# Kernel tuning notes

Measured on AMD Instinct MI355X. Metric: run time of the kernel, lower is better.

The kernel has to match this reference:

```python
"""One inference step of a 2-layer YOCO-style hybrid decoder: layer 0 is a Hawk/Griffin RG-LRU recurrent block,
layer 1 is a stick-breaking attention block that reads one K/V computed once from the residual stream after
the last RG-LRU layer. Every layer is a single gated mixer sub-layer with sandwich RMSNorm:
    x <- x + RMSNorm_post(mixer(RMSNorm_pre(x)))

Inputs:
  x_prompt   (BATCH, SEQ, D_MODEL)           new sequences, positions 0..SEQ-1
  x_sample   (DEC_BATCH, DEC_SEQ, D_MODEL)   new tokens at positions PAST_LEN..PAST_LEN+DEC_SEQ-1
  cache_k    (N_PHYS_PAGES, PAGE_SIZE, KV_HEADS, HEAD_DIM)  paged shared K pool
  cache_v    (N_PHYS_PAGES, PAGE_SIZE, KV_HEADS, HEAD_DIM)  paged shared V pool
  state_conv (DEC_BATCH, N_A_LAYERS, CONV_W-1, D_RNN)       last conv input rows per RG-LRU layer
  state_h    (DEC_BATCH, N_A_LAYERS, D_RNN)                 RG-LRU hidden state per RG-LRU layer
  page_table (DEC_BATCH, N_PAGES) int32, N_PAGES = PAST_LEN // PAGE_SIZE
  weights (see setup_inputs)

Output tuple:
  (y_prompt        (BATCH, SEQ, D_MODEL),
   y_sample        (DEC_BATCH, DEC_SEQ, D_MODEL),
   state_conv_prompt (BATCH, N_A_LAYERS, CONV_W-1, D_RNN),
   state_h_prompt    (BATCH, N_A_LAYERS, D_RNN),
   cache_k_prompt    (BATCH, SEQ, KV_HEADS, HEAD_DIM),
   cache_v_prompt    (BATCH, SEQ, KV_HEADS, HEAD_DIM),
   state_conv_sample (DEC_BATCH, N_A_LAYERS, CONV_W-1, D_RNN),
   state_h_sample    (DEC_BATCH, N_A_LAYERS, D_RNN),
   cache_k_sample    (DEC_BATCH, DEC_SEQ, KV_HEADS, HEAD_DIM),
   cache_v_sample    (DEC_BATCH, DEC_SEQ, KV_HEADS, HEAD_DIM))
"""
import math
import jax, jax.numpy as jnp
from jax import lax

D_MODEL = 2048
BATCH = 2
SEQ = 4096
DEPTH = 2
DEC_BATCH = 32
DEC_SEQ = 4
PAST_LEN = 8192
PAGE_SIZE = 128

N_A_LAYERS = DEPTH // 2
N_B_LAYERS = DEPTH - N_A_LAYERS
D_RNN = (D_MODEL * 5) // 4
LRU_BLOCK = 256
N_LRU_BLOCKS = D_RNN // LRU_BLOCK
CONV_W = 4
LRU_C = 8.0
HEAD_DIM = 128
N_HEADS = D_MODEL // HEAD_DIM
KV_HEADS = 4
GROUP = N_HEADS // KV_HEADS
ATT_WIDTH = N_HEADS * HEAD_DIM
KV_WIDTH = KV_HEADS * HEAD_DIM
Q_BLOCK = 128
LOGIT_BIAS_INIT = -8.0
EPS = 1e-6


def rms_norm(x, g):
    xf = x.astype(jnp.float32)
    y = xf * lax.rsqrt(jnp.mean(xf * xf, axis=-1, keepdims=True) + EPS)
    return (y * g.astype(jnp.float32)).astype(x.dtype)


def rglru_mixer(u, conv_buf, h0, w_in, conv_w, conv_b, w_r, b_r, w_i, b_i, lam, w_out):
    """u (B,T,D); conv_buf (B,CONV_W-1,D_RNN); h0 (B,D_RNN). Returns out (B,T,D), new buf, final h."""
    B, T, _ = u.shape
    proj = u @ w_in
    xr, gate = proj[..., :D_RNN], proj[..., D_RNN:]
    xpad = jnp.concatenate([conv_buf.astype(xr.dtype), xr], axis=1)
    xc = conv_b + xpad[:, 0:T] * conv_w[0]
    for k in range(1, CONV_W):
        xc = xc + xpad[:, k:k + T] * conv_w[k]
    new_buf = xpad[:, T:]
    xb = xc.reshape(B, T, N_LRU_BLOCKS, LRU_BLOCK)
    r = jax.nn.sigmoid(jnp.einsum('btnc,ncd->btnd', xb, w_r).reshape(B, T, D_RNN) + b_r)
    i = jax.nn.sigmoid(jnp.einsum('btnc,ncd->btnd', xb, w_i).reshape(B, T, D_RNN) + b_i)
    log_a = -LRU_C * r.astype(jnp.float32) * jax.nn.softplus(-lam.astype(jnp.float32))
    a = jnp.exp(log_a)
    b = jnp.sqrt(-jnp.expm1(2.0 * log_a)) * (i * xc).astype(jnp.float32)

    def step(h, ab):
        a_t, b_t = ab
        h = a_t * h + b_t
        return h, h

    h_last, hs = lax.scan(step, h0.astype(jnp.float32),
                          (jnp.swapaxes(a, 0, 1), jnp.swapaxes(b, 0, 1)))
    y = jnp.swapaxes(hs, 0, 1).astype(u.dtype) * jax.nn.silu(gate)
    return y @ w_out, new_buf, h_last


def stick_breaking_block(qb, qpos, k, v, kpos, bias):
    """qb (B,QB,KV,G,dh); qpos (QB,); k,v (B,S,KV,dh); kpos (S,); bias (KV,G). Strictly causal stick-breaking."""
    z = jnp.einsum('bqkgd,bskd->bkgqs', qb, k).astype(jnp.float32) / math.sqrt(HEAD_DIM)
    z = z + bias.astype(jnp.float32)[None, :, :, None, None]
    mask = kpos[None, :] < qpos[:, None]
    log_keep = jnp.where(mask, jax.nn.log_sigmoid(-z), 0.0)
    suffix = lax.cumsum(log_keep, axis=4, reverse=True) - log_keep
    attn = jnp.where(mask, jnp.exp(jax.nn.log_sigmoid(z) + suffix), 0.0)
    o = jnp.einsum('bkgqs,bskd->bqkgd', attn.astype(v.dtype), v)
    return o.reshape(qb.shape[0], qb.shape[1], ATT_WIDTH)


def stick_breaking_mixer(u, k, v, q_pos, k_pos, w_in, bias, w_out):
    """u (B,T,D); shared k,v (B,S,KV,dh). Query-side projection, logit bias and SiLU gate are per layer."""
    B, T, _ = u.shape
    proj = u @ w_in
    q, gate = proj[..., :ATT_WIDTH], proj[..., ATT_WIDTH:]
    qb_len = min(Q_BLOCK, T)
    n_blk = T // qb_len
    qs = q.reshape(B, n_blk, qb_len, KV_HEADS, GROUP, HEAD_DIM).transpose(1, 0, 2, 3, 4, 5)
    ps = q_pos.reshape(n_blk, qb_len)
    bias_g = bias.reshape(KV_HEADS, GROUP)
    o = lax.map(lambda a: stick_breaking_block(a[0], a[1], k, v, k_pos, bias_g), (qs, ps))
    o = jnp.swapaxes(o, 0, 1).reshape(B, T, ATT_WIDTH)
    return (o * jax.nn.silu(gate)) @ w_out


def run_group(x, conv_state, h_state, past_k, past_v, g_pre, g_post, a_w_in, a_conv_w, a_conv_b,
              a_w_r, a_b_r, a_w_i, a_b_i, a_lambda, a_w_out, kv_norm, w_k, w_v, b_w_in, b_logit, b_w_out):
    B, T, _ = x.shape
    P = past_k.shape[1]
    q_pos = P + jnp.arange(T, dtype=jnp.int32)
    k_pos = jnp.arange(P + T, dtype=jnp.int32)
    new_bufs, new_hs = [], []
    k_new = v_new = k_all = v_all = None
    for layer in range(DEPTH):
        u = rms_norm(x, g_pre[layer])
        if layer < N_A_LAYERS:
            out, buf, hl = rglru_mixer(u, conv_state[:, layer], h_state[:, layer], a_w_in[layer],
                                       a_conv_w[layer], a_conv_b[layer], a_w_r[layer], a_b_r[layer],
                                       a_w_i[layer], a_b_i[layer], a_lambda[layer], a_w_out[layer])
            new_bufs.append(buf)
            new_hs.append(hl)
        else:
            j = layer - N_A_LAYERS
            out = stick_breaking_mixer(u, k_all, v_all, q_pos, k_pos, b_w_in[j], b_logit[j], b_w_out[j])
        x = x + rms_norm(out, g_post[layer])
        if layer == N_A_LAYERS - 1:
            s = rms_norm(x, kv_norm)
            k_new = (s @ w_k).reshape(B, T, KV_HEADS, HEAD_DIM)
            v_new = (s @ w_v).reshape(B, T, KV_HEADS, HEAD_DIM)
            k_all = jnp.concatenate([past_k.astype(k_new.dtype), k_new], axis=1)
            v_all = jnp.concatenate([past_v.astype(v_new.dtype), v_new], axis=1)
    return x, jnp.stack(new_bufs, axis=1), jnp.stack(new_hs, axis=1), k_new, v_new


def setup_inputs(seed: int = 0) -> dict:
    key = jax.random.key(seed)
    ks = jax.random.split(key, 24)
    f32 = jnp.float32
    n_pages = PAST_LEN // PAGE_SIZE
    n_used = DEC_BATCH * n_pages
    n_phys = n_used + max(1, n_used // 4)
    nrm = lambda k, shape, s: jax.random.normal(k, shape, f32) * s
    x_prompt = nrm(ks[0], (BATCH, SEQ, D_MODEL), 1.0)
    x_sample = nrm(ks[1], (DEC_BATCH, DEC_SEQ, D_MODEL), 1.0)
    cache_k = nrm(ks[2], (n_phys, PAGE_SIZE, KV_HEADS, HEAD_DIM), 1.0)
    cache_v = nrm(ks[3], (n_phys, PAGE_SIZE, KV_HEADS, HEAD_DIM), 1.0)
    state_conv = nrm(ks[4], (DEC_BATCH, N_A_LAYERS, CONV_W - 1, D_RNN), 1.0)
    state_h = nrm(ks[5], (DEC_BATCH, N_A_LAYERS, D_RNN), 0.5)
    page_table = jax.random.permutation(ks[6], n_phys)[:n_used].astype(jnp.int32).reshape(DEC_BATCH, n_pages)
    g_pre = 1.0 + nrm(ks[7], (DEPTH, D_MODEL), 0.05)
    g_post = 1.0 + nrm(ks[8], (DEPTH, D_MODEL), 0.05)
    a_w_in = nrm(ks[9], (N_A_LAYERS, D_MODEL, 2 * D_RNN), D_MODEL ** -0.5)
    a_conv_w = nrm(ks[10], (N_A_LAYERS, CONV_W, D_RNN), CONV_W ** -0.5)
    a_conv_b = nrm(ks[11], (N_A_LAYERS, D_RNN), 0.01)
    a_w_r = nrm(ks[12], (N_A_LAYERS, N_LRU_BLOCKS, LRU_BLOCK, LRU_BLOCK), LRU_BLOCK ** -0.5)
    a_b_r = nrm(ks[13], (N_A_LAYERS, D_RNN), 0.01)
    a_w_i = nrm(ks[14], (N_A_LAYERS, N_LRU_BLOCKS, LRU_BLOCK, LRU_BLOCK), LRU_BLOCK ** -0.5)
    a_b_i = nrm(ks[15], (N_A_LAYERS, D_RNN), 0.01)
    a_c = jax.random.uniform(ks[16], (N_A_LAYERS, D_RNN), f32, minval=0.9, maxval=0.999)
    a_base = a_c ** (1.0 / LRU_C)
    a_lambda = jnp.log(a_base) - jnp.log1p(-a_base)
    a_w_out = nrm(ks[17], (N_A_LAYERS, D_RNN, D_MODEL), D_RNN ** -0.5)
    kv_norm = 1.0 + nrm(ks[18], (D_MODEL,), 0.05)
    w_k = nrm(ks[19], (D_MODEL, KV_WIDTH), D_MODEL ** -0.5)
    w_v = nrm(ks[20], (D_MODEL, KV_WIDTH), D_MODEL ** -0.5)
    b_w_in = nrm(ks[21], (N_B_LAYERS, D_MODEL, 2 * ATT_WIDTH), D_MODEL ** -0.5)
    b_logit = LOGIT_BIAS_INIT + nrm(ks[23], (N_B_LAYERS, N_HEADS), 0.1)
    b_w_out = nrm(ks[22], (N_B_LAYERS, ATT_WIDTH, D_MODEL), ATT_WIDTH ** -0.5)
    return {"x_prompt": x_prompt, "x_sample": x_sample, "cache_k": cache_k, "cache_v": cache_v,
            "state_conv": state_conv, "state_h": state_h, "page_table": page_table,
            "g_pre": g_pre, "g_post": g_post, "a_w_in": a_w_in, "a_conv_w": a_conv_w,
            "a_conv_b": a_conv_b, "a_w_r": a_w_r, "a_b_r": a_b_r, "a_w_i": a_w_i, "a_b_i": a_b_i,
            "a_lambda": a_lambda, "a_w_out": a_w_out, "kv_norm": kv_norm, "w_k": w_k, "w_v": w_v,
            "b_w_in": b_w_in, "b_logit": b_logit, "b_w_out": b_w_out}


def reference(x_prompt, x_sample, cache_k, cache_v, state_conv, state_h, page_table, g_pre, g_post,
              a_w_in, a_conv_w, a_conv_b, a_w_r, a_b_r, a_w_i, a_b_i, a_lambda, a_w_out, kv_norm,
              w_k, w_v, b_w_in, b_logit, b_w_out):
    weights = (g_pre, g_post, a_w_in, a_conv_w, a_conv_b, a_w_r, a_b_r, a_w_i, a_b_i, a_lambda,
               a_w_out, kv_norm, w_k, w_v, b_w_in, b_logit, b_w_out)
    Bp = x_prompt.shape[0]
    zero_conv = jnp.zeros((Bp, N_A_LAYERS, CONV_W - 1, D_RNN), x_prompt.dtype)
    zero_h = jnp.zeros((Bp, N_A_LAYERS, D_RNN), jnp.float32)
    empty_kv = jnp.zeros((Bp, 0, KV_HEADS, HEAD_DIM), x_prompt.dtype)
    y_prompt, conv_p, h_p, k_p, v_p = run_group(x_prompt, zero_conv, zero_h, empty_kv, empty_kv, *weights)
    Bs, n_pages = page_table.shape
    past_k = cache_k[page_table].reshape(Bs, n_pages * PAGE_SIZE, KV_HEADS, HEAD_DIM)
    past_v = cache_v[page_table].reshape(Bs, n_pages * PAGE_SIZE, KV_HEADS, HEAD_DIM)
    y_sample, conv_s, h_s, k_s, v_s = run_group(x_sample, state_conv, state_h, past_k, past_v, *weights)
    return (y_prompt, y_sample, conv_p, h_p, k_p, v_p, conv_s, h_s, k_s, v_s)
```

## Files before the change

### kernel.hip

```cpp
#include <hip/hip_runtime.h>
#include <cstdio>
#include <cstdint>

#ifndef MK_N_LAUNCHES
#define MK_N_LAUNCHES 1
#endif

namespace pg8 {
#define PG8_LAS __attribute__((address_space(3)))
typedef unsigned short bf16_t;
typedef short bf16x8 __attribute__((ext_vector_type(8)));
typedef float f32x4 __attribute__((ext_vector_type(4)));
typedef unsigned u32x4 __attribute__((ext_vector_type(4)));
typedef unsigned u32x2 __attribute__((ext_vector_type(2)));
constexpr int BM = 256, BK = 64, HALF = 128, HTB = HALF * BK * 2, STAGE_BYTES = 8 * HTB, NXCD = 8, WGM = 8;

__host__ __device__ __forceinline__ int lds_byte(int r, int c) { const int st = (r >> 4) * 2 + (c >> 5), rr = r & 15, cc = c & 31, ob = rr * 64 + cc * 2; return st * 1024 + (ob ^ (((ob >> 9) & 1) << 5)); }
__host__ __device__ __forceinline__ void stage_rc(int b, int& R, int& C) { const int st = b / 1024, sb = b % 1024, swz = sb ^ (((sb >> 9) & 1) << 5); R = (st >> 1) * 16 + swz / 64; C = (st & 1) * 32 + (swz % 64) / 2; }
__host__ __device__ __forceinline__ int perm32(int rho) { const int n = rho >> 4, i = rho & 15; return 8 * (i >> 2) + 4 * n + (i & 3); }

struct Unit { int pm, pn, nt, aux; const char* a; const char* b; };
struct Gemm { int lda, ldb; };

struct Order {
// ... 701 lines not shown
    auto loadv = [&](int blk) { const size_t tb = tokbase(blk);
#pragma unroll
        for (int j = 0; j < 8; ++j) { const int key = (j < 4) ? 4 * kq + j : 16 + 4 * kq + (j - 4); const f32x4* vp = (const f32x4*)(CV + ((tb + key) * 4 + kvh) * HD + 4 * n);
            vr[0][j] = *(vp); vr[1][j] = *(vp + 16); } };
    f32x4 z[2]; bf16x8 pb;
    auto qk_part = [&]() {
#pragma unroll
        for (int h = 0; h < 2; ++h)
#pragma unroll
            for (int sl = 0; sl < 4; ++sl) { const f32x4 a = kr[h][sl][0], b = kr[h][sl][1]; LAS unsigned char* kw = kl + (16 * h + 4 * sl + kq) * 272 + 8 * n;
                *(LAS v2u*)kw = (v2u){pk2(a[0], a[1]), pk2(a[2], a[3])}; *(LAS v2u*)(kw + 128) = (v2u){pk2(b[0], b[1]), pk2(b[2], b[3])}; }
#pragma unroll
        for (int h = 0; h < 2; ++h) { z[h] = (f32x4){bias2, bias2, bias2, bias2};
#pragma unroll
            for (int sl = 0; sl < 4; ++sl) { const bf16x8 kf = *(const LAS bf16x8*)(kl + (16 * h + n) * 272 + 64 * sl + 16 * kq);
                z[h] = __builtin_amdgcn_mfma_f32_16x16x32_bf16(kf, qf[sl], z[h], 0, 0, 0); } } };
    auto sb_part = [&]() {
        float L[8];
#pragma unroll
        for (int r = 0; r < 4; ++r) { L[r] = lg2(1.0f + ex2(z[0][r])); L[4 + r] = lg2(1.0f + ex2(z[1][r])); }
        v4u lw; lw.x = pk2(L[0], L[1]); lw.y = pk2(L[2], L[3]); lw.z = pk2(L[4], L[5]); lw.w = pk2(L[6], L[7]);
        const bf16x8 lb = __builtin_bit_cast(bf16x8, lw);
        f32x4 cA = z[0] + R, cB = z[1] + R, tot = (f32x4){0.f, 0.f, 0.f, 0.f};
        cA = __builtin_amdgcn_mfma_f32_16x16x32_bf16(tA, lb, cA, 0, 0, 0);
        cB = __builtin_amdgcn_mfma_f32_16x16x32_bf16(tB, lb, cB, 0, 0, 0);
        tot = __builtin_amdgcn_mfma_f32_16x16x32_bf16(tN, lb, tot, 0, 0, 0);
        v4u pw; pw.x = pk2(ex2(cA[0]), ex2(cA[1])); pw.y = pk2(ex2(cA[2]), ex2(cA[3])); pw.z = pk2(ex2(cB[0]), ex2(cB[1])); pw.w = pk2(ex2(cB[2]), ex2(cB[3]));
        pb = __builtin_bit_cast(bf16x8, pw);
        R += tot[0]; };
    auto pv_part = [&]() {
#pragma unroll
        for (int hf = 0; hf < 2; ++hf)
#pragma unroll
            for (int i = 0; i < 4; ++i) { v4u w; w.x = pk2(vr[hf][0][i], vr[hf][1][i]); w.y = pk2(vr[hf][2][i], vr[hf][3][i]); w.z = pk2(vr[hf][4][i], vr[hf][5][i]); w.w = pk2(vr[hf][6][i], vr[hf][7][i]);
                o[hf][i] = __builtin_amdgcn_mfma_f32_16x16x32_bf16(__builtin_bit_cast(bf16x8, w), pb, o[hf][i], 0, 0, 0); } };
    loadk(15); loadv(15);
    for (int blk = 15; blk >= 1; --blk) {
        qk_part(); __builtin_amdgcn_sched_barrier(0);
        loadk(blk - 1); __builtin_amdgcn_sched_barrier(0);
        sb_part(); pv_part(); __builtin_amdgcn_sched_barrier(0);
        loadv(blk - 1); __builtin_amdgcn_sched_barrier(0);
    }
    qk_part(); sb_part(); pv_part();
    float* po = PO + ((size_t)wu * 16 + n) * HD;
#pragma unroll
    for (int hf = 0; hf < 2; ++hf)
#pragma unroll
        for (int r = 0; r < 4; ++r) *(f32x4*)(po + 64 * hf + 16 * kq + 4 * r) = (f32x4){o[hf][0][r], o[hf][1][r], o[hf][2][r], o[hf][3][r]};
    if (kq == 0) LT[wu * 16 + n] = R;
}

__device__ __forceinline__ void s_combine(int pair, const float* out, const bf16* QB, const bf16* G2, const float* blogit, const float* PO, const float* LT, bf16* AO) {
    const int t = threadIdx.x, n = t >> 5, d = 4 * (t & 31);
    const int sb = pair >> 2, kvh = pair & 3, itok = n >> 2, head = kvh * 4 + (n & 3), mrow = MPROMPT + sb * 4 + itok;
    const size_t qoff = (size_t)mrow * DM + head * HD + d;
    const v2u qw = *(const v2u*)(QB + qoff);
    const float q4[4] = {bflo(qw.x), bfhi(qw.x), bflo(qw.y), bfhi(qw.y)};
    const float bias2 = blogit[head] * LOG2E;
    float R = 0.f; f32x4 O = (f32x4){0.f, 0.f, 0.f, 0.f};
#pragma unroll
    for (int j = 3; j >= 0; --j) {
        const f32x4 k4 = *(const f32x4*)(out + O_KS + (size_t)(sb * 4 + j) * KVW + kvh * HD + d);
        float part = (q4[0] * k4[0] + q4[1] * k4[1]) + (q4[2] * k4[2] + q4[3] * k4[3]);
#pragma unroll
        for (int s = 1; s < 32; s <<= 1) part += __shfl_xor(part, s);
        if (j < itok) { const float z = part + bias2, L = lg2(1.0f + ex2(z)); R -= L; const float P = ex2(z + R);
            const f32x4 v4 = *(const f32x4*)(out + O_VS + (size_t)(sb * 4 + j) * KVW + kvh * HD + d); O += v4 * P; }
    }
    for (int c = 15; c >= 0; --c) { const float w = ex2(R); const f32x4 po = *(const f32x4*)(PO + ((size_t)(pair * 16 + c) * 16 + n) * HD + d); O += po * w; R += LT[(pair * 16 + c) * 16 + n]; }
    const v2u gw = *(const v2u*)(G2 + qoff);
    v2u w; w.x = pk2(O[0] * bflo(gw.x), O[1] * bfhi(gw.x)); w.y = pk2(O[2] * bflo(gw.y), O[3] * bfhi(gw.y));
    *(v2u*)(AO + qoff) = w;
}
}

struct Args { const float* in[24]; float* out; unsigned char* ws; int ph_lo, ph_hi, li, mode; };
__global__ void __launch_bounds__(NWAVES * 64, 2) yoco_fwd(Args args) {
    extern __shared__ __attribute__((aligned(16))) unsigned char lds_raw[];
    LAS unsigned char* lds = (LAS unsigned char*)lds_raw;
    volatile LAS unsigned* MISC = (volatile LAS unsigned*)(lds + MISC_OFF);
    const int tid0 = threadIdx.x;
    const int G = gridDim.x; const int bx = blockIdx.x; const int vcu = (G % 8 == 0) ? (bx % 8) * (G / 8) + bx / 8 : bx;
    unsigned char* ws = args.ws; float* out = args.out;
    gu32* ctl = (gu32*)(ws + WS_CTL);
    const float* x_prompt = args.in[0]; const float* x_sample = args.in[1]; const float* cache_k = args.in[2]; const float* cache_v = args.in[3];
    const float* state_conv = args.in[4]; const float* state_h = args.in[5]; const int* page_table = (const int*)args.in[6];
    const float* g_pre = args.in[7]; const float* g_post = args.in[8]; const float* a_w_in = args.in[9]; const float* a_conv_w = args.in[10]; const float* a_conv_b = args.in[11];
    const float* a_w_r = args.in[12]; const float* a_b_r = args.in[13]; const float* a_w_i = args.in[14]; const float* a_b_i = args.in[15]; const float* a_lambda = args.in[16];
    const float* a_w_out = args.in[17]; const float* kv_norm = args.in[18]; const float* w_k = args.in[19]; const float* w_v = args.in[20]; const float* b_w_in = args.in[21];
    const float* b_logit = args.in[22]; const float* b_w_out = args.in[23];
    bf16* W1T = (bf16*)(ws + WS_W1T); bf16* WGT = (bf16*)(ws + WS_WGT); bf16* W3T = (bf16*)(ws + WS_W3T); bf16* W4T = (bf16*)(ws + WS_W4T); bf16* W5T = (bf16*)(ws + WS_W5T);
    float* CL = (float*)(ws + WS_CL); float* SA = (float*)(ws + WS_SA); float* SB = (float*)(ws + WS_SB); float* LT = (float*)(ws + WS_LT); float* PO = (float*)(ws + WS_PO); float* XB = (float*)(ws + WS_XB); float* SQ2 = (float*)(ws + WS_SQ2);
    bf16* XN = (bf16*)(ws + WS_XN); bf16* XR = (bf16*)(ws + WS_XR); bf16* GT = (bf16*)(ws + WS_GT); bf16* XC = (bf16*)(ws + WS_XC); bf16* Y = (bf16*)(ws + WS_Y);
    unsigned* AB = (unsigned*)(ws + WS_AL); bf16* OUTB = (bf16*)(ws + WS_OUT); float* OUTS = (float*)(ws + WS_OUTS); bf16* X1B = (bf16*)(ws + WS_X1);
    bf16* KB = (bf16*)(ws + WS_KB); bf16* VT = (bf16*)(ws + WS_VT); bf16* QB = (bf16*)(ws + WS_QB); bf16* G2 = (bf16*)(ws + WS_G2); bf16* AO = (bf16*)(ws + WS_AO);

    for (int u = tid0; u < (LDS_BYTES - LDSCTL_OFF) / 4; u += NWAVES * 64) ((LAS unsigned*)(lds + LDSCTL_OFF))[u] = 0u;
    __syncthreads();
    const int lo = args.ph_lo, hi = args.ph_hi;
    XcdBarrier bar; bar.bar = (unsigned*)(ctl + CW_BAR) + args.li * XCD_BAR_WORDS; bar.x = 0; bar.st = nullptr;
    if (hi - lo > 1) bar = xcd_barrier_post((unsigned*)(ctl + CW_BAR) + args.li * XCD_BAR_WORDS, MISC + 8);
#define GRID_BAR() xcd_barrier(bar)
#ifndef TEST_ONLY_PHASE
#define TEST_ONLY_PHASE -1
#endif
#define IN(k) ((TEST_ONLY_PHASE < 0 || TEST_ONLY_PHASE == (k)) && lo <= (k) && (k) < hi)
#define BOTH(k) (IN(k) && IN((k) + 1))
    const int NGW = G * NWAVES, NGT = G * NWAVES * 64;
#define EARLY_S(G_, bx_) ((G_) == 256 && (bx_) >= 660 - 2 * 256)
#define PHASE_IDS() int tid_p = threadIdx.x; asm volatile("" : "+v"(tid_p)); const int tid = tid_p, lane = tid & 63, wave = __builtin_amdgcn_readfirstlane(tid >> 6), gw = vcu * NWAVES + wave, gt = vcu * (NWAVES * 64) + tid; (void)lane; (void)gw; (void)gt

    if (IN(0)) {
        PHASE_IDS();
        LAS float* scr = (LAS float*)(lds + RING_OFF + wave * 16384);
        constexpr int I_W1 = 32 * 160, I_WG = 40 * 16, NITEMS = I_W1 + I_WG;
        for (int it = gw; it < NITEMS; it += NGW) {
            int r = it;
            if (r < I_W1) { tr_item(a_w_in, 5120, 2048, 160, W1T, r, g_pre, 1.0f, scr, lane); continue; } r -= I_W1;
            const int sm = r >> 4, hb = sm >> 1, gi = sm & 1, nb = hb >> 1, hf = hb & 1;
            tr_item((gi ? a_w_i : a_w_r) + (size_t)nb * 65536 + 128 * hf, 256, 256, 4, WGT + (size_t)(hb * 256 + gi * 128) * 256, r & 15, nullptr, 1.0f, scr, lane);
        }
        for (int ch = gt; ch < DR; ch += NGT) CL[ch] = -8.0f * LOG2E * log1pf(expf(-a_lambda[ch]));
        for (int m = gw; m < MPAD; m += NGW) {
            bf16* orow = XN + (size_t)m * DM;
            if (m < MREAL) { const float* xr = (m < MPROMPT) ? x_prompt + (size_t)m * DM : x_sample + (size_t)(m - MPROMPT) * DM;
                f32x4 v[8]; load_row8(xr, lane, v); const float rs = 1.0f / sqrtf(wave_sum(sumsq8(v)) * (1.0f / DM) + EPS); store_row8_bf16(orow, lane, v, rs); }
            else {
#pragma unroll
                for (int j = 0; j < 8; ++j) ((v2u*)orow)[64 * j + lane] = (v2u){0u, 0u}; }
        }
        if (BOTH(0)) GRID_BAR();
    }
    if (IN(1)) {
        pg8::Gemm g{2048, 2048}; pg8::Order S; S.init(XN, W1T, 2048, 2048, 32, 20, 2048, 1, 32, 0, G, bx);
        EpiG1 E{XR, GT};
        pg8::gemm_phase<EpiG1, pg8::Order, true, true>(lds + RING_OFF, g, S, E);
        const int nbusy = (S.nP + S.nS) - ((S.nP + S.nS - 1) / G) * G;
        if (bx >= nbusy) {
            int tid_d = threadIdx.x; asm volatile("" : "+v"(tid_d)); const int lane_d = tid_d & 63, wave_d = __builtin_amdgcn_readfirstlane(tid_d >> 6);
            LAS float* scr = (LAS float*)(lds + RING_OFF + wave_d * 16384);
            constexpr int I_W3 = 40 * 64, I_WK = 32 * 16, I_WQ = 32 * 64, I_W5 = 32 * 64, NDEF = I_W3 + 2 * I_WK + 2 * I_WQ + I_W5;
            for (int it = (bx - nbusy) * NWAVES + wave_d; it < NDEF; it += (G - nbusy) * NWAVES) {
                int r = it;
                if (r < I_W3) { tr_item(a_w_out, 2048, 2560, 64, W3T, r, nullptr, 1.0f, scr, lane_d); continue; } r -= I_W3;
                if (r < I_WK) { tr_item(w_k, 512, 2048, 16, W4T, r, kv_norm, 1.0f, scr, lane_d); continue; } r -= I_WK;
                if (r < I_WK) { tr_item(w_v, 512, 2048, 16, W4T + (size_t)512 * 2048, r, kv_norm, 1.0f, scr, lane_d); continue; } r -= I_WK;
                if (r < I_WQ) { tr_item(b_w_in, 4096, 2048, 64, W4T + (size_t)1024 * 2048, r, g_pre + DM, QSCALE, scr, lane_d); continue; } r -= I_WQ;
                if (r < I_WQ) { tr_item(b_w_in + 2048, 4096, 2048, 64, W4T + (size_t)3072 * 2048, r, g_pre + DM, 1.0f, scr, lane_d); continue; } r -= I_WQ;
                tr_item(b_w_out, 2048, 2048, 64, W5T, r, nullptr, 1.0f, scr, lane_d);
            }
        }
        if (BOTH(1)) GRID_BAR();
    }
    if (IN(2)) {
        PHASE_IDS();
        for (int task = gt; task < 256 * 320 + 32 * 320; task += NGT) {
            const bool samp = task >= 256 * 320; const int tk = samp ? task - 256 * 320 : task; const int rb = tk / 320, cg = tk % 320, ch = 8 * cg;
            float w[4][8], cb[8], x3[8], x2[8], x1[8];
#pragma unroll
            for (int k = 0; k < 4; ++k) { const f32x4 a = *(const f32x4*)(a_conv_w + k * DR + ch), b = *(const f32x4*)(a_conv_w + k * DR + ch + 4);
                w[k][0] = a.x; w[k][1] = a.y; w[k][2] = a.z; w[k][3] = a.w; w[k][4] = b.x; w[k][5] = b.y; w[k][6] = b.z; w[k][7] = b.w; }
            { const f32x4 a = *(const f32x4*)(a_conv_b + ch), b = *(const f32x4*)(a_conv_b + ch + 4); cb[0] = a.x; cb[1] = a.y; cb[2] = a.z; cb[3] = a.w; cb[4] = b.x; cb[5] = b.y; cb[6] = b.z; cb[7] = b.w; }
            int m0, nrows;
            if (!samp) { m0 = 32 * rb; nrows = 32;
                if ((m0 & 4095) != 0) { unpack8(*(const v4u*)(XR + (size_t)(m0 - 3) * DR + ch), x3); unpack8(*(const v4u*)(XR + (size_t)(m0 - 2) * DR + ch), x2); unpack8(*(const v4u*)(XR + (size_t)(m0 - 1) * DR + ch), x1); }
                else {
#pragma unroll
                    for (int j = 0; j < 8; ++j) { x3[j] = 0.f; x2[j] = 0.f; x1[j] = 0.f; } }
            } else { m0 = MPROMPT + 4 * rb; nrows = 4; const float* sc = state_conv + (size_t)rb * 3 * DR + ch;
#pragma unroll
                for (int j = 0; j < 8; ++j) { x3[j] = sc[j]; x2[j] = sc[DR + j]; x1[j] = sc[2 * DR + j]; } }
            for (int r0 = 0; r0 < nrows; r0 += 4) {
                v4u xw[4];
#pragma unroll
                for (int i = 0; i < 4; ++i) xw[i] = *(const v4u*)(XR + (size_t)(m0 + r0 + i) * DR + ch);
#pragma unroll
                for (int i = 0; i < 4; ++i) {
                    float x0[8]; unpack8(xw[i], x0);
                    float xc[8];
#pragma unroll
                    for (int j = 0; j < 8; ++j) { xc[j] = cb[j] + w[0][j] * x3[j] + w[1][j] * x2[j] + w[2][j] * x1[j] + w[3][j] * x0[j]; x3[j] = x2[j]; x2[j] = x1[j]; x1[j] = x0[j]; }
                    v4u o; o.x = pk2(xc[0], xc[1]); o.y = pk2(xc[2], xc[3]); o.z = pk2(xc[4], xc[5]); o.w = pk2(xc[6], xc[7]);
                    *(v4u*)(XC + (size_t)(m0 + r0 + i) * DR + ch) = o;
                }
            }
            float* so = nullptr;
            if (samp) so = out + O_CVS + (size_t)rb * 3 * DR + ch;
            else if (((m0 + 32) & 4095) == 0) so = out + O_CVP + (size_t)(m0 >> 12) * 3 * DR + ch;
            if (so) {
#pragma unroll
                for (int j = 0; j < 8; ++j) { so[j] = x3[j]; so[DR + j] = x2[j]; so[2 * DR + j] = x1[j]; } }
        }
        if (BOTH(2)) GRID_BAR();
    }
    if (IN(3)) {
        pg8::Gemm g{DR, 256}; pg8::Order S; S.init(XC, WGT, DR, 256, 32, 20, 256, 1, 32, 1, G, bx);
        EpiLru E{XC, AB, a_b_r, a_b_i, CL, SA, SB, (LAS float*)(lds + LDSCTL_OFF + 1024)};
        pg8::gemm_phase<EpiLru, pg8::Order, true, true>(lds + RING_OFF, g, S, E);
        if (BOTH(3)) GRID_BAR();
    }
    if (IN(5)) {
        PHASE_IDS();
        for (int task = gt; task < 96 * (DR / 2); task += NGT) {
            if (task >= 64 * (DR / 2)) {
                const int ts = task - 64 * (DR / 2), sb = ts / (DR / 2), ch = 2 * (ts % (DR / 2)); const f32x2_t h0s = *(const f32x2_t*)(state_h + (size_t)sb * DR + ch); float h[2] = {h0s.x, h0s.y};
#pragma unroll
                for (int i = 0; i < 4; ++i) { const size_t o = (size_t)(MPROMPT + sb * 4 + i) * DR + ch; const v2u w = *(const v2u*)(AB + o); const unsigned g = *(const unsigned*)(GT + o);
                    h[0] = ex2(bflo(w.x)) * h[0] + bfhi(w.x); h[1] = ex2(bflo(w.y)) * h[1] + bfhi(w.y); *(unsigned*)(Y + o) = pk2(h[0] * bflo(g), h[1] * bfhi(g)); }
                *(f32x2_t*)(out + O_HS + (size_t)sb * DR + ch) = (f32x2_t){h[0], h[1]};
                continue; }
            const int bc = task / (DR / 2), ch = 2 * (task % (DR / 2)), b = bc >> 5, c = bc & 31; const size_t m0 = (size_t)b * SEQ + c * 128;
            float h0 = 0.f, h1 = 0.f;
            for (int cc0 = 0; cc0 < c; cc0 += 8) {
                f32x2_t sa[8], sb2[8];
#pragma unroll
                for (int j = 0; j < 8; ++j) { const int cc = (cc0 + j < c) ? cc0 + j : c - 1; sa[j] = *(const f32x2_t*)(SA + (size_t)(b * 32 + cc) * DR + ch); sb2[j] = *(const f32x2_t*)(SB + (size_t)(b * 32 + cc) * DR + ch); }
#pragma unroll
                for (int j = 0; j < 8; ++j) if (cc0 + j < c) { h0 = sa[j].x * h0 + sb2[j].x; h1 = sa[j].y * h1 + sb2[j].y; } }
            const unsigned* ap = AB + m0 * DR + ch; const bf16* gp = GT + m0 * DR + ch; bf16* yp = Y + m0 * DR + ch;
            for (int t = 0; t < 128; t += 16) { v2u w[16]; unsigned gg[16];
#pragma unroll
                for (int j = 0; j < 16; ++j) { w[j] = *(const v2u*)(ap + (size_t)(t + j) * DR); gg[j] = *(const unsigned*)(gp + (size_t)(t + j) * DR); }
#pragma unroll
                for (int j = 0; j < 16; ++j) { h0 = ex2(bflo(w[j].x)) * h0 + bfhi(w[j].x); h1 = ex2(bflo(w[j].y)) * h1 + bfhi(w[j].y); *(unsigned*)(yp + (size_t)(t + j) * DR) = pk2(h0 * bflo(gg[j]), h1 * bfhi(gg[j])); } }
            if (c == 31) *(f32x2_t*)(out + O_HP + (size_t)b * DR + ch) = (f32x2_t){h0, h1};
        }
        if (BOTH(5)) GRID_BAR();
    }
    if (IN(6)) {
        unsigned* sga = (unsigned*)(ctl + CW_SGA);
        pg8::Gemm g{DR, DR}; pg8::Order S; S.init(Y, W3T, DR, DR, 32, 8, DR, 10, 32, 0, G, bx);
        S.sig = sga; S.sig_lo = 0; S.sig_hi = 8; S.sig_wg = true;
        EpiNorm<0> E{ws, x_prompt, nullptr, g_post, args.li, (LAS float*)(lds + LDSCTL_OFF + 1024)};
        pg8::gemm_phase<EpiNorm<0>, pg8::Order, true, true>(lds + RING_OFF, g, S, E);
        if (bx >= G - 128) {
            PHASE_IDS();
            LAS float* red = (LAS float*)(lds + LDSCTL_OFF + 1024);
            if (wave == 0) { for (unsigned sp = 0; __hip_atomic_load(sga, __ATOMIC_RELAXED, __HIP_MEMORY_SCOPE_AGENT) < 80u && sp < (1u << 20); ++sp) __builtin_amdgcn_s_sleep(2);
                __builtin_amdgcn_fence(__ATOMIC_ACQUIRE, "agent"); asm volatile("s_waitcnt vmcnt(0)" ::: "memory"); }
            __syncthreads();
            const int ms = bx - (G - 128), m = MPROMPT + ms, c4 = wave * 256 + lane * 4;
            f32x4 t[10];
#pragma unroll
            for (int sp = 0; sp < 10; ++sp) t[sp] = *(const f32x4*)(OUTS + ((size_t)sp * 256 + ms) * DM + c4);
            const f32x4 xv = *(const f32x4*)(x_sample + (size_t)ms * DM + c4), gv = *(const f32x4*)(g_post + c4);
            f32x4 o = t[0];
#pragma unroll
            for (int sp = 1; sp < 10; ++sp) o += t[sp];
            const float q = wave_sum((o[0] * o[0] + o[1] * o[1]) + (o[2] * o[2] + o[3] * o[3]));
            if (lane == 0) red[wave] = q;
            __syncthreads();
            const float rs = 1.0f / sqrtf((((red[0] + red[1]) + (red[2] + red[3])) + ((red[4] + red[5]) + (red[6] + red[7]))) * (1.0f / DM) + EPS);
            const f32x4 x1 = xv + o * rs * gv;
            *(v2u*)(X1B + (size_t)m * DM + c4) = (v2u){pk2(x1[0], x1[1]), pk2(x1[2], x1[3])};
            const float q2 = wave_sum((x1[0] * x1[0] + x1[1] * x1[1]) + (x1[2] * x1[2] + x1[3] * x1[3]));
            if (lane == 0) SQ2[(size_t)m * 8 + wave] = q2;
        }
        if (BOTH(6)) GRID_BAR();
    }
    if (IN(8)) {
        unsigned* sig = (unsigned*)(ctl + CW_SIG + 64 * args.li);
        pg8::Gemm g{2048, 2048}; pg8::Order S; S.init(X1B, W4T, 2048, 2048, 32, 20, 2048, 1, 32, 0, G, bx);
        S.sfirst = true; S.sig = sig; S.sig_lo = 4; S.sig_hi = 12;
        EpiG4 E{out, KB, VT, QB, G2, SQ2};
        pg8::gemm_phase<EpiG4, pg8::Order, true, true>(lds + RING_OFF, g, S, E);
        if (EARLY_S(G, bx)) {
            PHASE_IDS();
            for (unsigned sp = 0; __hip_atomic_load(sig, __ATOMIC_RELAXED, __HIP_MEMORY_SCOPE_AGENT) < 64u && sp < (1u << 20); ++sp) __builtin_amdgcn_s_sleep(2);
            __builtin_amdgcn_fence(__ATOMIC_ACQUIRE, "agent");
            asm volatile("s_waitcnt vmcnt(0)" ::: "memory");
            if (wave < 4) for (int g8 = gw; g8 < 2048; g8 += NGW) { const int j = g8 >> 2; sba::s_waveunit((((j >> 4) * 4 + (g8 & 3)) << 4) | (j & 15), cache_k, cache_v, page_table, QB, b_logit, PO, LT, lds + RING_OFF + wave * 8704); }
        }
        if (BOTH(8)) GRID_BAR();
    }
    if (IN(9)) {
        PHASE_IDS();
        const int spos = (vcu % 5 == 0) ? 0 : (vcu % 5 == 4) ? 2 : 1;
        const bool early = EARLY_S(G, bx);
        for (int step = 0; step < 3; ++step) {
            if (step == spos && !(args.mode & 1) && (!early || wave >= 4)) for (int g8 = gw; g8 < 2048; g8 += NGW) { const int j = g8 >> 2; sba::s_waveunit((((j >> 4) * 4 + (g8 & 3)) << 4) | (j & 15), cache_k, cache_v, page_table, QB, b_logit, PO, LT, lds + RING_OFF + wave * 8704); }
            if (step == spos && !(args.mode & 1)) __syncthreads();
            if (step < 2 && !(args.mode & 2)) {
                if (G == 256) {
                    const int x = vcu >> 5, j = vcu & 31, t = j >> 2, b = x >> 2, h = (x & 3) * 4 + (j & 3);
                    const int qa = (t == 0) ? 13 : (t == 1) ? 12 : (t == 2) ? 11 : (t == 3) ? 8 : (t == 4) ? 7 : (t == 5) ? 15 : (t == 6) ? 14 : 10;
                    const int qc = (t == 0) ? 0 : (t == 1) ? 1 : (t == 2) ? 2 : (t == 3) ? 5 : (t == 4) ? 6 : (t == 5) ? 3 : (t == 6) ? 4 : 9;
                    const float bias2 = b_logit[h] * LOG2E; const bool longfirst = (j & 1) == 0;
                    sba::p_unit(b, h, ((step == 0) == longfirst) ? qa : qc, QB, KB, VT, G2, AO, bias2, lds + RING_OFF);
                } else for (int pu = vcu; pu < 256; pu += G) {
                    const int bh = pu >> 3, s = pu & 7, b = bh >> 4, h = bh & 15; const float bias2 = b_logit[h] * LOG2E; const bool longfirst = (pu & 1) == 0;
                    sba::p_unit(b, h, ((step == 0) == longfirst) ? 15 - s : s, QB, KB, VT, G2, AO, bias2, lds + RING_OFF);
                }
            }
        }
        if (BOTH(9)) GRID_BAR();
    }
    if (IN(11)) {
        unsigned* cmb = (unsigned*)(ctl + CW_CMB + 64 * args.li);
        { PHASE_IDS();
          const int half = G / 2; int ndone = 0;
          if (bx >= half) for (int pair = bx - half; pair < 128; pair += G - half) { sba::s_combine(pair, out, QB, G2, b_logit, PO, LT, AO); ++ndone; }
          if (ndone) { asm volatile("s_waitcnt vmcnt(0)" ::: "memory"); __syncthreads();
              if (tid == 0) { __builtin_amdgcn_fence(__ATOMIC_RELEASE, "agent"); asm volatile("s_waitcnt vmcnt(0)" ::: "memory"); (void)__hip_atomic_fetch_add(cmb, (unsigned)ndone, __ATOMIC_RELAXED, __HIP_MEMORY_SCOPE_AGENT); } } }
        pg8::Gemm g{DM, DM}; pg8::Order S; S.init(AO, W5T, DM, DM, 32, 8, DM, 8, 32, 0, G, bx);
        S.wait_cnt = cmb; S.wait_n = 128u;
        EpiOut E{OUTB, OUTS, DM};
        pg8::gemm_phase<EpiOut, pg8::Order, true, true>(lds + RING_OFF, g, S, E);
        if (BOTH(11)) GRID_BAR();
    }
    if (IN(12)) {
        PHASE_IDS();
        f32x4 gp[8]; load_row8(g_post + DM, lane, gp);
        for (int m = gw; m < MREAL; m += NGW) {
            f32x4 o[8], x[8]; load_row8_bf16(X1B + (size_t)m * DM, lane, x);
            if (m < MPROMPT) load_row8_bf16(OUTB + (size_t)m * DM, lane, o);
            else { load_row8(OUTS + (size_t)(m - MPROMPT) * DM, lane, o);
                for (int sp = 1; sp < 8; ++sp) { f32x4 t[8]; load_row8(OUTS + ((size_t)sp * 256 + (m - MPROMPT)) * DM, lane, t);
#pragma unroll
                    for (int j = 0; j < 8; ++j) o[j] += t[j]; } }
            const float rs = 1.0f / sqrtf(wave_sum(sumsq8(o)) * (1.0f / DM) + EPS);
            float* yo = (m < MPROMPT) ? out + O_YP + (size_t)m * DM : out + O_YS + (size_t)(m - MPROMPT) * DM;
#pragma unroll
            for (int j = 0; j < 8; ++j) ((f32x4*)yo)[64 * j + lane] = x[j] + o[j] * rs * gp[j];
        }
    }
#undef IN
#undef BOTH
#undef GRID_BAR
}

extern "C" void kernel_launch(void* const* d_in, const int* in_sizes, int n_in, void* d_out, int out_size, void* d_ws, size_t ws_size, hipStream_t stream) {
    static int grid = 0;
    if (grid == 0) {
        if (n_in != 24 || (size_t)out_size != O_END || ws_size < WS_END) { fprintf(stderr, "kernel_launch: unexpected shapes: n_in %d out %d ws %zu\n", n_in, out_size, ws_size); grid = -1; return; }
        int dev = 0, cus = 0, per_cu = 0;
        if (hipGetDevice(&dev) != hipSuccess || hipDeviceGetAttribute(&cus, hipDeviceAttributeMultiprocessorCount, dev) != hipSuccess) { grid = -1; return; }
        if (hipFuncSetAttribute((const void*)yoco_fwd, hipFuncAttributeMaxDynamicSharedMemorySize, LDS_BYTES) != hipSuccess) { fprintf(stderr, "kernel_launch: hipFuncSetAttribute failed\n"); grid = -1; return; }
        if (hipOccupancyMaxActiveBlocksPerMultiprocessor(&per_cu, (const void*)yoco_fwd, NWAVES * 64, LDS_BYTES) != hipSuccess || per_cu < 1)
            fprintf(stderr, "kernel_launch: occupancy query reports %d workgroups per CU\n", per_cu);
        (void)hipGetLastError();
        grid = cus;
    }
    if (grid < 0) return;
    if (hipMemsetAsync((char*)d_ws + WS_CTL, 0, CTL_ZERO_BYTES, stream) != hipSuccess) return;
    Args a{};
    for (int i = 0; i < 24; ++i) a.in[i] = (const float*)d_in[i];
    a.out = (float*)d_out; a.ws = (unsigned char*)d_ws;
    if (N_LAUNCHES == 1) { a.ph_lo = 0; a.ph_hi = NPHASE; a.li = 0; hipLaunchKernelGGL(yoco_fwd, dim3(grid), dim3(NWAVES * 64), LDS_BYTES, stream, a); }
    else for (int p = 0; p < NPHASE; ++p) { a.ph_lo = p; a.ph_hi = p + 1; a.li = p; hipLaunchKernelGGL(yoco_fwd, dim3(grid), dim3(NWAVES * 64), LDS_BYTES, stream, a); }
#ifdef PROBE_EXTRA
    { const int extra[] = {PROBE_EXTRA}; int li = 20;
      for (int pe : extra) { const int p = pe % 100; a.mode = pe / 100; a.ph_lo = p; a.ph_hi = p + 1; a.li = li++; hipLaunchKernelGGL(yoco_fwd, dim3(grid), dim3(NWAVES * 64), LDS_BYTES, stream, a); } }
#endif
}
```

Measured before the change: 1.024 ms.

## Fuse final post-RMSNorm residual into output GEMM epilogue and drop grid barrier

The separate final phase that applied the post-norm and residual after a grid-wide barrier is removed. Prompt rows now go through a normalizing GEMM epilogue (EpiNorm), and the decode rows are handled by the last 128 workgroups. Those workgroups wait on a signal counter, sum the split-K partials, then normalize and write the output. This removes one grid barrier and an extra pass over the output rows, at the cost of spin-waiting on an atomic counter and more complex cross-workgroup signalling.

```diff
diff --git a/kernel.hip b/kernel.hip
--- a/kernel.hip
+++ b/kernel.hip
@@ -1027,26 +1027,31 @@
           if (bx >= half) for (int pair = bx - half; pair < 128; pair += G - half) { sba::s_combine(pair, out, QB, G2, b_logit, PO, LT, AO); ++ndone; }
           if (ndone) { asm volatile("s_waitcnt vmcnt(0)" ::: "memory"); __syncthreads();
               if (tid == 0) { __builtin_amdgcn_fence(__ATOMIC_RELEASE, "agent"); asm volatile("s_waitcnt vmcnt(0)" ::: "memory"); (void)__hip_atomic_fetch_add(cmb, (unsigned)ndone, __ATOMIC_RELAXED, __HIP_MEMORY_SCOPE_AGENT); } } }
+        unsigned* sgb = (unsigned*)(ctl + CW_SGB);
         pg8::Gemm g{DM, DM}; pg8::Order S; S.init(AO, W5T, DM, DM, 32, 8, DM, 8, 32, 0, G, bx);
         S.wait_cnt = cmb; S.wait_n = 128u;
-        EpiOut E{OUTB, OUTS, DM};
-        pg8::gemm_phase<EpiOut, pg8::Order, true, true>(lds + RING_OFF, g, S, E);
-        if (BOTH(11)) GRID_BAR();
-    }
-    if (IN(12)) {
-        PHASE_IDS();
-        f32x4 gp[8]; load_row8(g_post + DM, lane, gp);
-        for (int m = gw; m < MREAL; m += NGW) {
-            f32x4 o[8], x[8]; load_row8_bf16(X1B + (size_t)m * DM, lane, x);
-            if (m < MPROMPT) load_row8_bf16(OUTB + (size_t)m * DM, lane, o);
-            else { load_row8(OUTS + (size_t)(m - MPROMPT) * DM, lane, o);
-                for (int sp = 1; sp < 8; ++sp) { f32x4 t[8]; load_row8(OUTS + ((size_t)sp * 256 + (m - MPROMPT)) * DM, lane, t);
-#pragma unroll
-                    for (int j = 0; j < 8; ++j) o[j] += t[j]; } }
-            const float rs = 1.0f / sqrtf(wave_sum(sumsq8(o)) * (1.0f / DM) + EPS);
-            float* yo = (m < MPROMPT) ? out + O_YP + (size_t)m * DM : out + O_YS + (size_t)(m - MPROMPT) * DM;
-#pragma unroll
-            for (int j = 0; j < 8; ++j) ((f32x4*)yo)[64 * j + lane] = x[j] + o[j] * rs * gp[j];
+        S.sig = sgb; S.sig_lo = 0; S.sig_hi = 8; S.sig_wg = true;
+        EpiNorm<1> E{ws, nullptr, out + O_YP, g_post + DM, args.li, (LAS float*)(lds + LDSCTL_OFF + 1024)};
+        pg8::gemm_phase<EpiNorm<1>, pg8::Order, true, true>(lds + RING_OFF, g, S, E);
+        if (bx >= G - 128) {
+            PHASE_IDS();
+            LAS float* red = (LAS float*)(lds + LDSCTL_OFF + 1024);
+            if (wave == 0) { for (unsigned sp = 0; __hip_atomic_load(sgb, __ATOMIC_RELAXED, __HIP_MEMORY_SCOPE_AGENT) < 64u && sp < (1u << 20); ++sp) __builtin_amdgcn_s_sleep(2);
+                __builtin_amdgcn_fence(__ATOMIC_ACQUIRE, "agent"); asm volatile("s_waitcnt vmcnt(0)" ::: "memory"); }
+            __syncthreads();
+            const int ms = bx - (G - 128), m = MPROMPT + ms, c4 = wave * 256 + lane * 4;
+            f32x4 t[8];
+#pragma unroll
+            for (int sp = 0; sp < 8; ++sp) t[sp] = *(const f32x4*)(OUTS + ((size_t)sp * 256 + ms) * DM + c4);
+            const v2u xw = *(const v2u*)(X1B + (size_t)m * DM + c4); const f32x4 gv = *(const f32x4*)(g_post + DM + c4);
+            f32x4 o = t[0];
+#pragma unroll
+            for (int sp = 1; sp < 8; ++sp) o += t[sp];
+            const float q = wave_sum((o[0] * o[0] + o[1] * o[1]) + (o[2] * o[2] + o[3] * o[3]));
+            if (lane == 0) red[wave] = q;
+            __syncthreads();
+            const float rs = 1.0f / sqrtf((((red[0] + red[1]) + (red[2] + red[3])) + ((red[4] + red[5]) + (red[6] + red[7]))) * (1.0f / DM) + EPS);
+            *(f32x4*)(out + O_YS + (size_t)ms * DM + c4) = (f32x4){bflo(xw.x), bfhi(xw.x), bflo(xw.y), bfhi(xw.y)} + o * rs * gv;
         }
     }
 #undef IN
```

Result: no change. 1.019 ms (median of 3 runs) (-0.6%).
